# Kernel tuning notes

Hardware: AMD Instinct MI355X
Metric: run time of the kernel (lower is better)

Reference implementation:

```python
"""Two-layer bidirectional hybrid encoder trunk (parallel gated branches).

Inputs: x (BATCH, SEQ, D_MODEL) float32 plus learned parameters (per-layer tensors stacked on a leading DEPTH axis).
Output: (BATCH, SEQ, D_MODEL).

16 learned meta tokens are prepended (positions 0..15). Each layer: RMSNorm -> one combined input projection whose
columns feed three parallel token mixers plus their SiLU gate paths plus the per-branch sigmoid merge gates:
  A) Hyena order-2 gated two-sided long convolution (implicit filters, FFT convolution, width-3 short convs)
  B) FNet Fourier mixing: real part of the 2-D DFT over (positions, group channels), 4 channel groups
  C) 2-D neighbourhood attention on the 64-wide token grid (min(8,ROWS) x 16 window, 2-D relative bias)
     plus the 16 meta tokens as always-visible keys
Each branch output * SiLU(gate) -> projection to D_MODEL -> * sigmoid(merge gate) -> sum -> output projection -> residual.
A final RMSNorm is applied and the meta tokens are dropped.
"""
import math
import numpy as np
import jax
import jax.numpy as jnp
from jax import lax

D_MODEL = 2048
BATCH = 1
SEQ = 16384
DEPTH = 2

N_META = 16
GRID_W = 64
C_HY = 1024
HY_ORDER = 2
HY_EMB = 33
HY_HID = 64
SHORT_K = 3
C_FN = 1024
FN_GROUPS = 4
C_NA = 1024
NA_HEADS = 16
NA_HEAD_DIM = C_NA // NA_HEADS
NA_KH_MAX = 8
NA_KW = 16
NA_QB = 16
NA_KU = 32
N_BRANCH = 3
EPS = 1e-6
NEG_INF = -1e30
SPLIT_SIZES = ((HY_ORDER + 1) * C_HY, C_HY, C_FN, C_FN, 3 * C_NA, C_NA, N_BRANCH * D_MODEL)
N_IN = sum(SPLIT_SIZES)


def rmsnorm(x, g):
    xf = x.astype(jnp.float32)
    y = xf * lax.rsqrt(jnp.mean(xf * xf, axis=-1, keepdims=True) + EPS)
    return (y * g.astype(jnp.float32)).astype(x.dtype)


def short_conv(x, w, b):
    L = x.shape[1]
    p = SHORT_K // 2
    xp = jnp.pad(x, ((0, 0), (p, p), (0, 0)))
    y = xp[:, 0:L] * w[0]
    for j in range(1, SHORT_K):
        y = y + xp[:, j:j + L] * w[j]
    return y + b


def hyena_filters(L, w1, b1, w2, b2, w3, b3, w4, freq, decay):
    f32 = jnp.float32
    t = jnp.linspace(0.0, 1.0, L, dtype=f32)[:, None]
    bands = (HY_EMB - 1) // 2
    w = 2.0 * math.pi * jnp.arange(L, dtype=f32)[:, None] / L
    f = jnp.linspace(1e-4, bands - 1, bands, dtype=f32)[None, :]
    z = jnp.concatenate([t, jnp.cos(f * w), -jnp.sin(f * w)], axis=-1)
    fr = freq.astype(f32)
    h = jnp.sin(fr * (z @ w1.astype(f32) + b1.astype(f32)))
    h = jnp.sin(fr * (h @ w2.astype(f32) + b2.astype(f32)))
    h = jnp.sin(fr * (h @ w3.astype(f32) + b3.astype(f32)))
    h = (h @ w4.astype(f32)).reshape(L, HY_ORDER, 2, C_HY)
    h = h * jnp.exp(-t[:, :, None, None] * jnp.abs(decay.astype(f32)))
    hf = h[:, :, 0]
    hb = h[:, :, 1]
    k = jnp.concatenate([hf, jnp.zeros((1, HY_ORDER, C_HY), f32), hb[1:][::-1]], axis=0)
    return jnp.fft.rfft(k, axis=0)


def fftconv(v, kf, skip):
    L = v.shape[1]
    vf = jnp.fft.rfft(v.astype(jnp.float32), n=2 * L, axis=1)
    y = jnp.fft.irfft(vf * kf[None], n=2 * L, axis=1)[:, :L]
    return y + v.astype(jnp.float32) * skip.astype(jnp.float32)


def hyena_mixer(u, x1, x2, kf, skip):
    z = fftconv(u, kf[:, 0], skip[0])
    z = x1.astype(jnp.float32) * z
    z = fftconv(z, kf[:, 1], skip[1])
    z = x2.astype(jnp.float32) * z
    return z.astype(u.dtype)


def fourier_mixer(xb):
    B, L, C = xb.shape
    xg = xb.astype(jnp.float32).reshape(B, L, FN_GROUPS, C // FN_GROUPS)
    y = jnp.fft.fft2(xg, axes=(1, 3), norm='ortho').real
    return y.reshape(B, L, C).astype(xb.dtype)


def na_tables(rows):
    kh = min(NA_KH_MAX, rows)
    rs = np.clip(np.arange(rows) - kh // 2, 0, rows - kh)
    cs = np.clip(np.arange(GRID_W) - NA_KW // 2, 0, GRID_W - NA_KW)
    ncb = GRID_W // NA_QB
    cu = np.clip(np.arange(ncb) * NA_QB - NA_KW // 2, 0, GRID_W - NA_KU)
    col_idx = cu[:, None] + np.arange(NA_KU)[None, :]
    qcol = np.arange(ncb)[:, None] * NA_QB + np.arange(NA_QB)[None, :]
    kcol = col_idx[:, None, :]
    qcs = cs[qcol][:, :, None]
    mask = (kcol >= qcs) & (kcol < qcs + NA_KW)
    dc_idx = np.clip(kcol - qcol[:, :, None] + NA_KW - 1, 0, 2 * NA_KW - 2)
    return kh, rs, col_idx, mask, dc_idx


def neighborhood_attention(q, k, v, rpb, meta_bias):
    B, Lt, _ = q.shape
    n = Lt - N_META
    rows = n // GRID_W
    kh, rs, col_idx, mask, dc_idx = na_tables(rows)
    H, dh = NA_HEADS, NA_HEAD_DIM
    scale = dh ** -0.5
    f32 = jnp.float32

    def heads(t):
        return t.reshape(B, Lt, H, dh).transpose(0, 2, 1, 3)

    qh, kh_, vh = heads(q), heads(k), heads(v)
    q_m, k_m, v_m = qh[:, :, :N_META], kh_[:, :, :N_META], vh[:, :, :N_META]

    def grid(t):
        return t[:, :, N_META:].reshape(B, H, rows, GRID_W, dh)

    q_g, k_g, v_g = grid(qh), grid(kh_), grid(vh)
    mb = meta_bias.astype(f32)
    rpb32 = rpb.astype(f32)

    s_m = jnp.einsum('bhqd,bhmd->bhqm', q_m, k_m).astype(f32) * scale + mb[None, :, None, :]
    o_m = jnp.einsum('bhqm,bhmd->bhqd', jax.nn.softmax(s_m, axis=-1).astype(v.dtype), v_m)

    ncb = GRID_W // NA_QB

    def row(args):
        q_r, r, r0 = args
        kb = lax.dynamic_slice_in_dim(k_g, r0, kh, axis=2)[:, :, :, col_idx]
        vb = lax.dynamic_slice_in_dim(v_g, r0, kh, axis=2)[:, :, :, col_idx]
        qb = q_r.reshape(B, H, ncb, NA_QB, dh)
        s_g = jnp.einsum('bhnqd,bhrnkd->bhnqrk', qb, kb).astype(f32) * scale
        dr = r0 + jnp.arange(kh, dtype=jnp.int32) - r + (NA_KH_MAX - 1)
        bias = jnp.take(rpb32, dr, axis=1)[:, :, dc_idx]
        s_g = s_g + bias.transpose(0, 2, 3, 1, 4)[None]
        s_g = jnp.where(mask[:, :, None, :], s_g, NEG_INF)
        s_x = jnp.einsum('bhnqd,bhmd->bhnqm', qb, k_m).astype(f32) * scale + mb[None, :, None, None, :]
        s = jnp.concatenate([s_g.reshape(B, H, ncb, NA_QB, kh * NA_KU), s_x], axis=-1)
        p = jax.nn.softmax(s, axis=-1).astype(v.dtype)
        p_g = p[..., :kh * NA_KU].reshape(B, H, ncb, NA_QB, kh, NA_KU)
        p_x = p[..., kh * NA_KU:]
        o = jnp.einsum('bhnqrk,bhrnkd->bhnqd', p_g, vb) + jnp.einsum('bhnqm,bhmd->bhnqd', p_x, v_m)
        return o.reshape(B, H, GRID_W, dh)

    o_rows = lax.map(row, (jnp.moveaxis(q_g, 2, 0), jnp.arange(rows, dtype=jnp.int32),
                           jnp.asarray(rs, dtype=jnp.int32)))
    o_g = jnp.moveaxis(o_rows, 0, 2).reshape(B, H, n, dh)
    o = jnp.concatenate([o_m, o_g], axis=2)
    return o.transpose(0, 2, 1, 3).reshape(B, Lt, C_NA)


def mixer_layer(h, norm_g, w_in, conv_w, conv_b, w1, b1, w2, b2, w3, b3, w4, freq, decay, skip,
                rpb, meta_bias, w_a, w_b, w_c, w_out):
    L = h.shape[1]
    xn = rmsnorm(h, norm_g)
    z = xn @ w_in
    idx = [int(i) for i in np.cumsum(SPLIT_SIZES)[:-1]]
    hy_in, hy_gate, fn_in, fn_gate, qkv, na_gate, merge = jnp.split(z, idx, axis=-1)
    hy_in = short_conv(hy_in, conv_w, conv_b)
    u, x1, x2 = jnp.split(hy_in, HY_ORDER + 1, axis=-1)
    kf = hyena_filters(L, w1, b1, w2, b2, w3, b3, w4, freq, decay)
    y_a = hyena_mixer(u, x1, x2, kf, skip) * jax.nn.silu(hy_gate)
    y_b = fourier_mixer(fn_in) * jax.nn.silu(fn_gate)
    q, k, v = jnp.split(qkv, 3, axis=-1)
    y_c = neighborhood_attention(q, k, v, rpb, meta_bias) * jax.nn.silu(na_gate)
    g_a, g_b, g_c = jnp.split(jax.nn.sigmoid(merge), N_BRANCH, axis=-1)
    m = g_a * (y_a @ w_a) + g_b * (y_b @ w_b) + g_c * (y_c @ w_c)
    return h + m @ w_out


def setup_inputs(seed: int = 0) -> dict:
    key = jax.random.key(seed)
    ks = jax.random.split(key, 24)

    def nrm(k, shape, std):
        return std * jax.random.normal(k, shape, jnp.float32)

    L = SEQ + N_META
    decay0 = jnp.linspace(math.log(1e-2) / 1.5, math.log(1e-2) / 0.3, C_HY, dtype=jnp.float32)
    return {
        'x': nrm(ks[0], (BATCH, SEQ, D_MODEL), 1.0),
        'meta_tokens': nrm(ks[1], (N_META, D_MODEL), 1.0),
        'norm_g': 1.0 + nrm(ks[2], (DEPTH, D_MODEL), 0.02),
        'w_in': nrm(ks[3], (DEPTH, D_MODEL, N_IN), D_MODEL ** -0.5),
        'hy_conv_w': nrm(ks[4], (DEPTH, SHORT_K, (HY_ORDER + 1) * C_HY), SHORT_K ** -0.5),
        'hy_conv_b': nrm(ks[5], (DEPTH, (HY_ORDER + 1) * C_HY), 0.02),
        'hy_flt_w1': nrm(ks[6], (DEPTH, HY_EMB, HY_HID), HY_EMB ** -0.5),
        'hy_flt_b1': nrm(ks[7], (DEPTH, HY_HID), 0.1),
        'hy_flt_w2': nrm(ks[8], (DEPTH, HY_HID, HY_HID), HY_HID ** -0.5),
        'hy_flt_b2': nrm(ks[9], (DEPTH, HY_HID), 0.1),
        'hy_flt_w3': nrm(ks[10], (DEPTH, HY_HID, HY_HID), HY_HID ** -0.5),
        'hy_flt_b3': nrm(ks[11], (DEPTH, HY_HID), 0.1),
        'hy_flt_w4': nrm(ks[12], (DEPTH, HY_HID, HY_ORDER * 2 * C_HY), 0.5 * L ** -0.5),
        'hy_flt_freq': 1.0 + nrm(ks[13], (DEPTH, HY_HID), 0.1),
        'hy_decay': jnp.broadcast_to(decay0, (DEPTH, HY_ORDER, 2, C_HY)) + nrm(ks[14], (DEPTH, HY_ORDER, 2, C_HY), 0.1),
        'hy_skip': nrm(ks[15], (DEPTH, HY_ORDER, C_HY), 0.5),
        'na_rpb': nrm(ks[16], (DEPTH, NA_HEADS, 2 * NA_KH_MAX - 1, 2 * NA_KW - 1), 0.1),
        'na_meta_bias': nrm(ks[17], (DEPTH, NA_HEADS, N_META), 0.1),
        'w_branch_a': nrm(ks[18], (DEPTH, C_HY, D_MODEL), C_HY ** -0.5),
        'w_branch_b': nrm(ks[19], (DEPTH, C_FN, D_MODEL), C_FN ** -0.5),
        'w_branch_c': nrm(ks[20], (DEPTH, C_NA, D_MODEL), C_NA ** -0.5),
        'w_out': nrm(ks[21], (DEPTH, D_MODEL, D_MODEL), D_MODEL ** -0.5),
        'final_g': 1.0 + nrm(ks[22], (D_MODEL,), 0.02),
    }


def reference(x, meta_tokens, norm_g, w_in, hy_conv_w, hy_conv_b, hy_flt_w1, hy_flt_b1, hy_flt_w2,
              hy_flt_b2, hy_flt_w3, hy_flt_b3, hy_flt_w4, hy_flt_freq, hy_decay, hy_skip, na_rpb,
              na_meta_bias, w_branch_a, w_branch_b, w_branch_c, w_out, final_g):
    B = x.shape[0]
    meta = jnp.broadcast_to(meta_tokens[None].astype(x.dtype), (B, N_META, D_MODEL))
    h = jnp.concatenate([meta, x], axis=1)
    for i in range(DEPTH):
        h = mixer_layer(h, norm_g[i], w_in[i], hy_conv_w[i], hy_conv_b[i],
                        hy_flt_w1[i], hy_flt_b1[i], hy_flt_w2[i], hy_flt_b2[i], hy_flt_w3[i], hy_flt_b3[i],
                        hy_flt_w4[i], hy_flt_freq[i], hy_decay[i], hy_skip[i],
                        na_rpb[i], na_meta_bias[i], w_branch_a[i], w_branch_b[i], w_branch_c[i], w_out[i])
    return rmsnorm(h, final_g)[:, N_META:]
```

## Files before the change

kernel.hip:

```cpp
#include <hip/hip_runtime.h>
#include <hip/hip_cooperative_groups.h>
#include <cstdio>
namespace cg = cooperative_groups;

#define LAS __attribute__((address_space(3)))
typedef unsigned short bf16_t;
typedef short bf16x8 __attribute__((ext_vector_type(8)));
typedef float f32x4 __attribute__((ext_vector_type(4)));
typedef unsigned u32x4 __attribute__((ext_vector_type(4)));
typedef unsigned u32x2 __attribute__((ext_vector_type(2)));

constexpr int L_TOK = 16400, LP = 16640, DM = 2048, NIN = 16384, NMETA = 16, NMAIN = 16384;
constexpr int FN1 = 164, FN2 = 100, FN1P = 192, PROWS = FN2 * FN1P;
constexpr int NTHREADS = 512, LDS_PHASE_BYTES = 155648, LDS_BYTES = LDS_PHASE_BYTES + 16;

constexpr size_t SZ_H = (size_t)LP * DM * 4, SZ_XN = (size_t)LP * DM * 2, SZ_XNP = (size_t)PROWS * DM * 2;
constexpr size_t OFF_H = 0;
constexpr size_t OFF_XN = OFF_H + SZ_H;
constexpr size_t OFF_XNP = OFF_XN + SZ_XN;
constexpr size_t OFF_A1 = OFF_XN;
constexpr size_t SZ_A1 = (size_t)FN1 * 1024 * 2 * 128 * 2;
constexpr size_t OFF_HYOUT = OFF_A1 + SZ_A1;
constexpr size_t SZ_HYOUT = (size_t)1024 * LP * 2;
static_assert(OFF_HYOUT + SZ_HYOUT <= OFF_XNP + SZ_XNP, "alias overflow");
// ... 50 lines not shown
__device__ __forceinline__ int perm32(int rho) { const int n = rho >> 4, i = rho & 15; return 8 * (i >> 2) + 4 * n + (i & 3); }

struct Unit { int pm, pn, aux; size_t offA, offB; };
struct Gemm { const char* base; int lda, ldb, nt, ksplit; long jumpA, jumpB; };

__device__ __forceinline__ void tile_map(int wgid, int nM, int nN, int& pm, int& pn) {
    const int nwg = nM * nN;
    { const int q = nwg / 8, r = nwg % 8, xcd = wgid % 8, off = wgid / 8; wgid = (xcd < r ? xcd * (q + 1) : r * (q + 1) + (xcd - r) * q) + off; }
    const int nig = 8 * nN, gid = wgid / nig, fm = gid * 8, gsz = (nM - fm) < 8 ? (nM - fm) : 8;
    pm = fm + ((wgid % nig) % gsz); pn = (wgid % nig) / gsz;
}

template <class Epi, class Sched>
__device__ __forceinline__ void gemm_phase(LAS unsigned char* lds, const Gemm g, const Sched& S, const Epi& E) {
    const int tid = opaque_tid(), wid = __builtin_amdgcn_readfirstlane(tid >> 6), lane = tid & 63, wr = wid >> 2, wc = wid & 3, fr = lane & 15, fq = lane >> 4;
    const int nt = g.nt;
    unsigned voffA[2], voffB[2];
#pragma unroll
    for (int i = 0; i < 2; ++i) { int R, C; stage_rc(tid * 16 + i * 8192, R, C); const int Rb = (R & ~31) + perm32(R & 31);
        voffA[i] = (unsigned)(R * g.lda + C) * 2u; voffB[i] = (unsigned)(Rb * g.ldb + C) * 2u; }
    const size_t kstep = (size_t)(BK * 2);
    const size_t hstepA = (size_t)HALF * g.lda * 2, hstepB = (size_t)HALF * g.ldb * 2;
    const unsigned ldsw = (unsigned)wid * 1024u;
    const int aoff = lds_byte(wr * 64 + fr, fq * 8), boff = lds_byte(wc * 32 + fr, fq * 8);
#define PG8_KA(p, t) ((p) + (size_t)(t) * kstep + ((t) >= g.ksplit ? g.jumpA : 0l))
#define PG8_KB(p, t) ((p) + (size_t)(t) * kstep + ((t) >= g.ksplit ? g.jumpB : 0l))
#define PG8_SA(b, h) (((b) * 2 + (h)) * HTB)
#define PG8_SB(b, h) ((4 + (b) * 2 + (h)) * HTB)
#define PG8_STAGE(bufoff, gbase, voff) do { _Pragma("unroll") for (int _i = 0; _i < 2; ++_i) \
        __builtin_amdgcn_global_load_lds((const unsigned*)((const char*)(gbase) + (voff)[_i]), (LAS unsigned*)(lds + (bufoff) + ldsw + _i * 8192), 16, 0, 0); } while (0)
#define PG8_LDA(dst, b, h) do { _Pragma("unroll") for (int m = 0; m < 4; ++m) _Pragma("unroll") for (int k = 0; k < 2; ++k) dst[m][k] = *(const LAS bf16x8*)(lds + PG8_SA(b, h) + aoff + m * 2048 + k * 1024); } while (0)
#define PG8_LDB(dst, b, h) do { _Pragma("unroll") for (int n = 0; n < 2; ++n) _Pragma("unroll") for (int k = 0; k < 2; ++k) dst[n][k] = *(const LAS bf16x8*)(lds + PG8_SB(b, h) + boff + n * 2048 + k * 1024); } while (0)
#define PG8_MMA(ai, bj, At, Bt) do { __builtin_amdgcn_s_setprio(1); _Pragma("unroll") for (int m = 0; m < 4; ++m) _Pragma("unroll") for (int n = 0; n < 2; ++n) _Pragma("unroll") for (int k = 0; k < 2; ++k) \
        acc[ai][bj][m][n] = __builtin_amdgcn_mfma_f32_16x16x32_bf16(Bt[n][k], At[m][k], acc[ai][bj][m][n], 0, 0, 0); __builtin_amdgcn_s_setprio(0); } while (0)
#define PG8_WAIT_V(n) asm volatile("s_waitcnt vmcnt(" #n ")" ::: "memory")
#define PG8_WAIT_L(n) asm volatile("s_waitcnt lgkmcnt(" #n ")" ::: "memory")
#define PG8_BAR __builtin_amdgcn_s_barrier()
#define PG8_SCHED __builtin_amdgcn_sched_barrier(0)
    Unit cur, nxt; int ui = 0;
    if (!S.next(0, cur)) return;
    f32x4 acc[2][2][4][2];
#pragma unroll
    for (int a = 0; a < 2; ++a)
#pragma unroll
        for (int b = 0; b < 2; ++b)
#pragma unroll
            for (int m = 0; m < 4; ++m)
#pragma unroll
                for (int n = 0; n < 2; ++n) acc[a][b][m][n] = (f32x4){0.f, 0.f, 0.f, 0.f};
    bf16x8 At[4][2], B0[2][2], B1[2][2];
    const char* cA = g.base + cur.offA; const char* cB = g.base + cur.offB;
    PG8_STAGE(PG8_SB(0, 0), cB, voffB); PG8_STAGE(PG8_SA(0, 0), cA, voffA); PG8_STAGE(PG8_SB(0, 1), cB + hstepB, voffB); PG8_STAGE(PG8_SA(0, 1), cA + hstepA, voffA);
    if (wr == 1) PG8_BAR;
    PG8_WAIT_V(4); PG8_BAR;
    PG8_STAGE(PG8_SB(1, 0), PG8_KB(cB, 1), voffB); PG8_STAGE(PG8_SA(1, 0), PG8_KA(cA, 1), voffA); PG8_STAGE(PG8_SB(1, 1), PG8_KB(cB, 1) + hstepB, voffB);
    PG8_WAIT_V(6); PG8_BAR;
    for (;;) {
        const bool has_next = S.next(ui + 1, nxt);
        const char* nA = has_next ? g.base + nxt.offA : cA; const char* nB = has_next ? g.base + nxt.offB : cB;
        for (int t = 0; t < nt; t += 2) {
            const bool last = (t == nt - 2);
            const char* a1 = PG8_KA(cA, t + 1);
            const char* a2 = last ? nA : PG8_KA(cA, t + 2); const char* b2 = last ? nB : PG8_KB(cB, t + 2);
            const char* a3 = last ? PG8_KA(nA, 1) : PG8_KA(cA, t + 3); const char* b3 = last ? PG8_KB(nB, 1) : PG8_KB(cB, t + 3);
            PG8_LDB(B0, 0, 0); PG8_SCHED; PG8_LDA(At, 0, 0); PG8_STAGE(PG8_SA(1, 1), a1 + hstepA, voffA);
            PG8_WAIT_L(8); PG8_BAR; PG8_WAIT_L(0); PG8_MMA(0, 0, At, B0); PG8_BAR; PG8_SCHED;
            PG8_LDB(B1, 0, 1); PG8_STAGE(PG8_SB(0, 0), b2, voffB);
            PG8_BAR; PG8_WAIT_L(0); PG8_MMA(0, 1, At, B1); PG8_BAR;
            PG8_LDA(At, 0, 1); PG8_STAGE(PG8_SA(0, 0), a2, voffA);
            PG8_BAR; PG8_WAIT_L(0); PG8_MMA(1, 0, At, B0); PG8_BAR; PG8_SCHED;
            PG8_STAGE(PG8_SB(0, 1), b2 + hstepB, voffB);
            PG8_WAIT_V(6); PG8_BAR; PG8_MMA(1, 1, At, B1); PG8_BAR;
            PG8_LDB(B0, 1, 0); PG8_SCHED; PG8_LDA(At, 1, 0); PG8_STAGE(PG8_SA(0, 1), a2 + hstepA, voffA);
            PG8_WAIT_L(8); PG8_BAR; PG8_WAIT_L(0); PG8_MMA(0, 0, At, B0); PG8_BAR; PG8_SCHED;
            PG8_LDB(B1, 1, 1); PG8_STAGE(PG8_SB(1, 0), b3, voffB);
            PG8_BAR; PG8_WAIT_L(0); PG8_MMA(0, 1, At, B1); PG8_BAR;
            PG8_LDA(At, 1, 1); PG8_STAGE(PG8_SA(1, 0), a3, voffA);
            PG8_BAR; PG8_WAIT_L(0); PG8_MMA(1, 0, At, B0); PG8_BAR; PG8_SCHED;
            PG8_STAGE(PG8_SB(1, 1), b3 + hstepB, voffB);
            PG8_WAIT_V(6); PG8_BAR; PG8_MMA(1, 1, At, B1); PG8_BAR;
        }
        E(acc, cur, wr, wc, fr, fq);
        if (!has_next) break;
#pragma unroll
        for (int a = 0; a < 2; ++a)
#pragma unroll
            for (int b = 0; b < 2; ++b)
#pragma unroll
                for (int m = 0; m < 4; ++m)
#pragma unroll
                    for (int n = 0; n < 2; ++n) acc[a][b][m][n] = (f32x4){0.f, 0.f, 0.f, 0.f};
        cur = nxt; cA = nA; cB = nB; ++ui;
    }
    PG8_WAIT_V(0);
    if (wr == 0) PG8_BAR;
    PG8_BAR;
#undef PG8_KA
#undef PG8_KB
#undef PG8_SA
#undef PG8_SB
#undef PG8_STAGE
#undef PG8_LDA
#undef PG8_LDB
#undef PG8_MMA
#undef PG8_WAIT_V
#undef PG8_WAIT_L
#undef PG8_BAR
#undef PG8_SCHED
}
}
using pg8::Unit; using pg8::Gemm;
#define ACC_T const f32x4 (&acc)[2][2][4][2]

enum { K_TOK = 0, K_HYIN = 1, K_F0 = 2, K_FNA = 3, K_FNB = 4, K_BR = 5, K_OUT = 6, K_IN = 7 };
struct SchedAny {
    int kind, G, c;
    __device__ __forceinline__ bool next(int i, Unit& u) const {
        const long Lx = (long)i * G + c;
        switch (kind) {
        case K_IN: {
            if (Lx < 3120) { int pn; pg8::tile_map((int)Lx, 65, 48, u.pm, pn); u.pn = pn < 4 ? 12 + pn : 16 + pn; u.aux = K_TOK;
                u.offA = OFF_XN + (size_t)u.pm * 256 * DM * 2; u.offB = OFF_WT + (size_t)u.pn * 256 * DM * 2; return true; }
            if (Lx < 3900) { pg8::tile_map((int)Lx - 3120, 12, 65, u.pm, u.pn); u.aux = K_HYIN;
                u.offA = OFF_WT + (size_t)u.pm * 256 * DM * 2; u.offB = OFF_XN + (size_t)u.pn * 256 * DM * 2; return true; }
            if (Lx < 4200) { pg8::tile_map((int)Lx - 3900, 4, 75, u.pm, u.pn); u.aux = K_F0;
                u.offA = OFF_WEFF + (size_t)u.pm * 256 * DM * 2; u.offB = OFF_XNP + (size_t)u.pn * 256 * DM * 2; return true; }
            return false; }
        case K_TOK: {
            if (Lx >= 65l * 48) return false; int pn; pg8::tile_map((int)Lx, 65, 48, u.pm, pn); u.pn = pn < 4 ? 12 + pn : 16 + pn; u.aux = 0;
            u.offA = OFF_XN + (size_t)u.pm * 256 * DM * 2; u.offB = OFF_WT + (size_t)u.pn * 256 * DM * 2; return true; }
        case K_HYIN: {
            if (Lx >= 12l * 65) return false; pg8::tile_map((int)Lx, 12, 65, u.pm, u.pn); u.aux = 0;
            u.offA = OFF_WT + (size_t)u.pm * 256 * DM * 2; u.offB = OFF_XN + (size_t)u.pn * 256 * DM * 2; return true; }
        case K_F0: {
            if (Lx >= 8l * 75) return false; pg8::tile_map((int)Lx, 8, 75, u.pm, u.pn); u.aux = 0;
            u.offA = OFF_WEFF + (size_t)u.pm * 256 * DM * 2; u.offB = OFF_XNP + (size_t)u.pn * 256 * DM * 2; return true; }
        case K_FNA: {
            if (Lx >= 2l * 400) return false; pg8::tile_map((int)Lx, 2, 400, u.pm, u.pn); u.aux = 0;
            u.offA = OFF_FA + (size_t)u.pm * 256 * 384 * 2; u.offB = OFF_ZT + (size_t)u.pn * 256 * FN1P * 2; return true; }
        case K_FNB: {
            if (Lx >= 164l * 4) return false; u.aux = (int)(Lx >> 2); u.pm = 0; u.pn = (int)(Lx & 3);
            u.offA = OFF_FB + (size_t)u.aux * 256 * 256 * 2; u.offB = OFF_A1 + (size_t)u.aux * 1024 * 256 * 2 + (size_t)u.pn * 256 * 256 * 2; return true; }
        case K_BR: {
            const int T = (i / 3) * G + c; if (T >= 64 * 8) return false; const int br = i % 3; pg8::tile_map(T, 64, 8, u.pm, u.pn); u.aux = br;
            u.offA = OFF_GATE + (size_t)br * SZ_GATE + (size_t)u.pm * 256 * 1024 * 2; u.offB = OFF_WA + (size_t)br * SZ_WBR + (size_t)u.pn * 256 * 1024 * 2; return true; }
        default: {
            if (Lx >= 64l * 8) return false; pg8::tile_map((int)Lx, 64, 8, u.pm, u.pn); u.aux = 0;
            u.offA = OFF_M + (size_t)u.pm * 256 * DM * 2; u.offB = OFF_WO + (size_t)u.pn * 256 * DM * 2; return true; }
        }
    }
};
#define ROWFENCE asm volatile("" ::: "memory")
#define HARDFENCE do { asm volatile("" ::: "memory"); __builtin_amdgcn_sched_barrier(0); } while (0)
struct EpiAny {
    int kind; unsigned char* ws; int layer; const float* xin; const float* metain;
    __device__ __forceinline__ void operator()(ACC_T, const Unit& u, int wr, int wc, int fr, int fq) const {
        const int rl0 = wr * 64 + fr, cl0 = wc * 32 + 8 * fq;
        const int ek = kind == K_IN ? u.aux : kind;
        if (ek == K_TOK) {
            const int t = u.pn; unsigned char* dst; unsigned ld; int c0, act;
            if (t < 16)      { dst = ws + OFF_GATE;               ld = 1024; c0 = (t - 12) * 256; act = 1; }
            else if (t < 24) { dst = ws + OFF_GATE + SZ_GATE;     ld = 1024; c0 = (t - 20) * 256; act = 1; }
            else if (t < 36) { dst = ws + OFF_QKV;                ld = 3072; c0 = (t - 24) * 256; act = 0; }
            else if (t < 40) { dst = ws + OFF_GATE + 2 * SZ_GATE; ld = 1024; c0 = (t - 36) * 256; act = 1; }
            else             { dst = ws + OFF_MERGE;              ld = 6144; c0 = (t - 40) * 256; act = 2; }
#pragma unroll
            for (int ai = 0; ai < 2; ++ai)
#pragma unroll
                for (int m = 0; m < 4; ++m) { const unsigned row = (unsigned)(u.pm * 256 + ai * 128 + m * 16 + rl0);
#pragma unroll
                    for (int bj = 0; bj < 2; ++bj) { const unsigned off = (row * ld + (unsigned)(c0 + bj * 128 + cl0)) * 2u; f32x4 v0 = acc[ai][bj][m][0], v1 = acc[ai][bj][m][1];
                        if (act == 1) {
#pragma unroll
                            for (int j = 0; j < 4; ++j) { v0[j] = silu_f(v0[j]); v1[j] = silu_f(v1[j]); } }
                        else if (act == 2) {
#pragma unroll
                            for (int j = 0; j < 4; ++j) { v0[j] = sigm_f(v0[j]); v1[j] = sigm_f(v1[j]); } }
                        u32x4 w; w.x = cvt_pk_bf16(v0[0], v0[1]); w.y = cvt_pk_bf16(v0[2], v0[3]); w.z = cvt_pk_bf16(v1[0], v1[1]); w.w = cvt_pk_bf16(v1[2], v1[3]);
                        *(u32x4*)(dst + off) = w; }
                    ROWFENCE; }
        } else if (ek == K_HYIN) {
            unsigned char* dst = ws + OFF_HYIN; const unsigned ld = LP;
#pragma unroll
            for (int ai = 0; ai < 2; ++ai)
#pragma unroll
                for (int m = 0; m < 4; ++m) { const unsigned row = (unsigned)(u.pm * 256 + ai * 128 + m * 16 + rl0);
#pragma unroll
                    for (int bj = 0; bj < 2; ++bj) { const unsigned off = (row * ld + (unsigned)(u.pn * 256 + bj * 128 + cl0)) * 2u; const f32x4 v0 = acc[ai][bj][m][0], v1 = acc[ai][bj][m][1];
                        u32x4 w; w.x = cvt_pk_bf16(v0[0], v0[1]); w.y = cvt_pk_bf16(v0[2], v0[3]); w.z = cvt_pk_bf16(v1[0], v1[1]); w.w = cvt_pk_bf16(v1[2], v1[3]);
                        *(u32x4*)(dst + off) = w; }
                    ROWFENCE; }
        } else if (ek == K_F0) {
            int rlx = rl0, clx = cl0; asm volatile("" : "+v"(rlx), "+v"(clx));
            unsigned char* dst = ws + OFF_ZT; const int g = u.pm; const unsigned colb0 = (unsigned)(u.pn * 256 + clx) * 2u;
#pragma unroll
            for (int ai = 0; ai < 2; ++ai)
#pragma unroll
                for (int m = 0; m < 4; ++m) { const int j = ai * 128 + m * 16 + rlx; const int part = j <= 128 ? 0 : 1; const int cp = j - 128 * part;
                    const unsigned o1 = (unsigned)(part * 1024 + g * 256 + cp) * (unsigned)(PROWS * 2) + colb0;
                    const bool mir = cp >= 1 && cp <= 127; const bool zim = part == 0 && !mir;
                    const unsigned o2 = (unsigned)((mir ? part : 1) * 1024 + g * 256 + (mir ? 256 - cp : cp)) * (unsigned)(PROWS * 2) + colb0;
                    const unsigned sgn = part == 1 ? 0x80008000u : 0u, msk = zim ? 0u : 0xffffffffu;
#pragma unroll
                    for (int bj = 0; bj < 2; ++bj) { const f32x4 v0 = acc[ai][bj][m][0], v1 = acc[ai][bj][m][1];
                        u32x4 w; w.x = cvt_pk_bf16(v0[0], v0[1]); w.y = cvt_pk_bf16(v0[2], v0[3]); w.z = cvt_pk_bf16(v1[0], v1[1]); w.w = cvt_pk_bf16(v1[2], v1[3]);
                        *(u32x4*)(dst + o1 + bj * 256) = w;
                        u32x4 wm; wm.x = (w.x ^ sgn) & msk; wm.y = (w.y ^ sgn) & msk; wm.z = (w.z ^ sgn) & msk; wm.w = (w.w ^ sgn) & msk;
                        *(u32x4*)(dst + o2 + bj * 256) = wm; }
                    ROWFENCE; }
        } else if (ek == K_FNA) {
            unsigned char* dst = ws + OFF_A1;
#pragma unroll
            for (int ai = 0; ai < 2; ++ai)
#pragma unroll
                for (int m = 0; m < 4; ++m) { const int k1 = ai * 128 + m * 16 + rl0;
                    if (k1 < FN1) {
#pragma unroll
                        for (int bj = 0; bj < 2; ++bj)
#pragma unroll
                            for (int n = 0; n < 2; ++n) { const int col = u.pn * 256 + bj * 128 + cl0 + 4 * n; const int ch = col / FN2, l2 = col - ch * FN2; const f32x4 v = acc[ai][bj][m][n];
                                u32x2 w; w.x = cvt_pk_bf16(v[0], v[1]); w.y = cvt_pk_bf16(v[2], v[3]);
                                *(u32x2*)(dst + ((unsigned)((k1 * 1024 + ch) * 2 + u.pm) * 128u + (unsigned)l2) * 2u) = w; } }
                    ROWFENCE; }
        } else if (ek == K_FNB) {
            unsigned char* dst = ws + OFF_GATE + SZ_GATE; const float scale = 1.0f / sqrtf((float)L_TOK * 256.0f);
#pragma unroll
            for (int ai = 0; ai < 2; ++ai)
#pragma unroll
                for (int m = 0; m < 4; ++m) { const int k2 = ai * 128 + m * 16 + rl0;
                    if (k2 < FN2) { const unsigned row = (unsigned)(u.aux + FN1 * k2);
#pragma unroll
                        for (int bj = 0; bj < 2; ++bj) { const unsigned off = (row * 1024u + (unsigned)(u.pn * 256 + bj * 128 + cl0)) * 2u; const u32x4 g = *(const u32x4*)(dst + off);
                            const f32x4 v0 = acc[ai][bj][m][0] * scale, v1 = acc[ai][bj][m][1] * scale;
                            u32x4 w; w.x = cvt_pk_bf16(v0[0] * lo_bf(g.x), v0[1] * hi_bf(g.x)); w.y = cvt_pk_bf16(v0[2] * lo_bf(g.y), v0[3] * hi_bf(g.y));
                            w.z = cvt_pk_bf16(v1[0] * lo_bf(g.z), v1[1] * hi_bf(g.z)); w.w = cvt_pk_bf16(v1[2] * lo_bf(g.w), v1[3] * hi_bf(g.w));
                            *(u32x4*)(dst + off) = w; } }
                    ROWFENCE; }
        } else if (ek == K_BR) {
            unsigned char* dst = ws + OFF_M; const unsigned char* mg = ws + OFF_MERGE; const int br = u.aux;
#pragma unroll
            for (int ai = 0; ai < 2; ++ai) { u32x4 gq[4][2], oq[4][2];
#pragma unroll
                for (int m = 0; m < 4; ++m) { const unsigned row = (unsigned)(u.pm * 256 + ai * 128 + m * 16 + rl0);
#pragma unroll
                    for (int bj = 0; bj < 2; ++bj) { const unsigned col = (unsigned)(u.pn * 256 + bj * 128 + cl0);
                        gq[m][bj] = *(const u32x4*)(mg + (row * 6144u + (unsigned)br * 2048u + col) * 2u);
                        if (br > 0) oq[m][bj] = *(const u32x4*)(dst + (row * (unsigned)DM + col) * 2u); else oq[m][bj] = (u32x4){0u, 0u, 0u, 0u}; } }
#pragma unroll
                for (int m = 0; m < 4; ++m) { const unsigned row = (unsigned)(u.pm * 256 + ai * 128 + m * 16 + rl0);
#pragma unroll
                    for (int bj = 0; bj < 2; ++bj) { const unsigned col = (unsigned)(u.pn * 256 + bj * 128 + cl0); const unsigned off = (row * (unsigned)DM + col) * 2u;
                        const u32x4 g = gq[m][bj], o = oq[m][bj]; const f32x4 v0 = acc[ai][bj][m][0], v1 = acc[ai][bj][m][1];
                        const float r0 = v0[0] * lo_bf(g.x) + lo_bf(o.x), r1 = v0[1] * hi_bf(g.x) + hi_bf(o.x), r2 = v0[2] * lo_bf(g.y) + lo_bf(o.y), r3 = v0[3] * hi_bf(g.y) + hi_bf(o.y);
                        const float r4 = v1[0] * lo_bf(g.z) + lo_bf(o.z), r5 = v1[1] * hi_bf(g.z) + hi_bf(o.z), r6 = v1[2] * lo_bf(g.w) + lo_bf(o.w), r7 = v1[3] * hi_bf(g.w) + hi_bf(o.w);
                        u32x4 w; w.x = cvt_pk_bf16(r0, r1); w.y = cvt_pk_bf16(r2, r3); w.z = cvt_pk_bf16(r4, r5); w.w = cvt_pk_bf16(r6, r7);
                        *(u32x4*)(dst + off) = w; } }
                ROWFENCE; }
        } else {
            unsigned char* dst = ws + OFF_H;
#pragma unroll
            for (int ai = 0; ai < 2; ++ai) { f32x4 oq[4][2][2];
#pragma unroll
                for (int m = 0; m < 4; ++m) { const unsigned row = (unsigned)(u.pm * 256 + ai * 128 + m * 16 + rl0);
                    const float* srow = layer == 0 ? (row < (unsigned)NMETA ? metain + (size_t)row * DM : xin + (size_t)(row - NMETA) * DM) : (const float*)(dst + (size_t)row * DM * 4);
#pragma unroll
                    for (int bj = 0; bj < 2; ++bj) { const unsigned col = (unsigned)(u.pn * 256 + bj * 128 + cl0); oq[m][bj][0] = *(const f32x4*)(srow + col); oq[m][bj][1] = *(const f32x4*)(srow + col + 4); } }
#pragma unroll
                for (int m = 0; m < 4; ++m) { const unsigned row = (unsigned)(u.pm * 256 + ai * 128 + m * 16 + rl0);
#pragma unroll
                    for (int bj = 0; bj < 2; ++bj) { const unsigned off = (row * (unsigned)DM + (unsigned)(u.pn * 256 + bj * 128 + cl0)) * 4u;
                        *(f32x4*)(dst + off) = oq[m][bj][0] + acc[ai][bj][m][0]; *(f32x4*)(dst + off + 16) = oq[m][bj][1] + acc[ai][bj][m][1]; } }
                ROWFENCE; }
        }
    }
};

__device__ void phase_prep0(const Params& p, unsigned char* smem) {
    const int tid = opaque_tid(), bid = blockIdx.x, G = gridDim.x;
    const size_t gtid = (size_t)bid * NTHREADS + tid, gstride = (size_t)G * NTHREADS;
    { bf16_t* fa = (bf16_t*)(p.ws + OFF_FA);
      for (size_t i = gtid; i < (size_t)512 * 384; i += gstride) { const int row = (int)(i / 384), col = (int)(i % 384); const int po = row >> 8, k1 = row & 255, pi = col / 192, l1 = col % 192; float v = 0.f;
          if (k1 < FN1 && l1 < FN1) { const int r = (k1 * l1) % FN1; const float a = 2.0f * (float)r / (float)FN1; const float cs = cospif(a), sn = sinpif(a);
              v = (po == 0) ? (pi == 0 ? cs : sn) : (pi == 0 ? -sn : cs); }
          fa[i] = f2bf(v); } }
    { bf16_t* fb = (bf16_t*)(p.ws + OFF_FB);
      for (size_t i = gtid; i < (size_t)FN1 * 65536; i += gstride) { const int k1 = (int)(i >> 16), k2 = (int)((i >> 8) & 255), kk = (int)(i & 255), part = kk >> 7, l2 = kk & 127; float v = 0.f;
          if (k2 < FN2 && l2 < FN2) { const int lp = k1 + FN1 * k2; const int r = (l2 * lp) % L_TOK; const float a = 2.0f * (float)r / (float)L_TOK; v = part == 0 ? cospif(a) : sinpif(a); }
          fb[i] = f2bf(v); } }
    { float* w1s = (float*)smem;
      float* w2s = w1s + 33 * 64;
      float* w3s = w2s + 64 * 64;
      const int lane = tid & 63, wv = tid >> 6;
      for (int layer = 0; layer < 2; ++layer) {
          __syncthreads();
          for (int i = tid; i < 33 * 64; i += NTHREADS) w1s[i] = p.f_w1[layer * 33 * 64 + i];
          for (int i = tid; i < 64 * 64; i += NTHREADS) { w2s[i] = p.f_w2[layer * 4096 + i]; w3s[i] = p.f_w3[layer * 4096 + i]; }
          __syncthreads();
          const float b1 = p.f_b1[layer * 64 + lane], b2 = p.f_b2[layer * 64 + lane], b3 = p.f_b3[layer * 64 + lane], fr = p.f_freq[layer * 64 + lane];
          bf16_t* h3 = (bf16_t*)(p.ws + OFF_H3) + (size_t)layer * L_TOK * 64;
          for (int lag = bid * 8 + wv; lag < L_TOK; lag += G * 8) {
              const float tt = (float)lag / (float)(L_TOK - 1); const float w = 6.283185307179586f * (float)lag / (float)L_TOK;
              float z = 0.f;
              if (lane == 0) z = tt;
              else if (lane < 33) { const int j = (lane - 1) & 15; const float f = 1e-4f + (float)j * ((15.0f - 1e-4f) / 15.0f); const float a = f * w; z = lane < 17 ? cosf(a) : -sinf(a); }
              float a1 = b1;
#pragma unroll 3
              for (int i = 0; i < 33; ++i) a1 += __shfl(z, i) * w1s[i * 64 + lane];
              const float h1 = sinf(fr * a1);
              float a2 = b2;
#pragma unroll 8
              for (int i = 0; i < 64; ++i) a2 += __shfl(h1, i) * w2s[i * 64 + lane];
              const float h2 = sinf(fr * a2);
              float a3 = b3;
#pragma unroll 8
              for (int i = 0; i < 64; ++i) a3 += __shfl(h2, i) * w3s[i * 64 + lane];
              h3[(size_t)lag * 64 + lane] = f2bf(sinf(fr * a3));
          }
      }
      __syncthreads(); }
}

__device__ void convert_matrix(const float* __restrict__ src, int K, int N, bf16_t* __restrict__ dst, int kshift  , int total, float* tile  ) {
    const int tid = opaque_tid(), G = gridDim.x; const int kl0 = tid >> 4, n4 = (tid & 15) * 4, nl = tid >> 3, k8 = (tid & 7) * 8;
    f32x4 pv0 = (f32x4){0.f, 0.f, 0.f, 0.f}, pv1 = pv0;
    int t = blockIdx.x;
    if (t < total) { const int kt = t & ((1 << kshift) - 1), nt_ = t >> kshift; const float* s = src + (size_t)(kt * 64 + kl0) * N + nt_ * 64 + n4; pv0 = *(const f32x4*)s; pv1 = *(const f32x4*)(s + (size_t)32 * N); }
    int buf = 0;
    for (; t < total; t += G) { float* tl = tile + buf * (64 * 65); const int kt = t & ((1 << kshift) - 1), nt_ = t >> kshift;
        tl[kl0 * 65 + n4] = pv0[0]; tl[kl0 * 65 + n4 + 1] = pv0[1]; tl[kl0 * 65 + n4 + 2] = pv0[2]; tl[kl0 * 65 + n4 + 3] = pv0[3];
        tl[(32 + kl0) * 65 + n4] = pv1[0]; tl[(32 + kl0) * 65 + n4 + 1] = pv1[1]; tl[(32 + kl0) * 65 + n4 + 2] = pv1[2]; tl[(32 + kl0) * 65 + n4 + 3] = pv1[3];
        { const int tn = t + G; if (tn < total) { const int kt2 = tn & ((1 << kshift) - 1), nt2 = tn >> kshift; const float* s = src + (size_t)(kt2 * 64 + kl0) * N + nt2 * 64 + n4; pv0 = *(const f32x4*)s; pv1 = *(const f32x4*)(s + (size_t)32 * N); } }
        __syncthreads();
        u32x4 w; w.x = cvt_pk_bf16(tl[(k8 + 0) * 65 + nl], tl[(k8 + 1) * 65 + nl]); w.y = cvt_pk_bf16(tl[(k8 + 2) * 65 + nl], tl[(k8 + 3) * 65 + nl]);
        w.z = cvt_pk_bf16(tl[(k8 + 4) * 65 + nl], tl[(k8 + 5) * 65 + nl]); w.w = cvt_pk_bf16(tl[(k8 + 6) * 65 + nl], tl[(k8 + 7) * 65 + nl]);
        *(u32x4*)(dst + (size_t)(nt_ * 64 + nl) * K + kt * 64 + k8) = w;
        buf ^= 1; }
    __syncthreads();
}

__device__ void phase_p1(const Params& p, int layer, unsigned char* smem) {
    const int tid = opaque_tid(), bid = blockIdx.x, G = gridDim.x;
    float* tile = (float*)smem;
    { const float* win = p.w_in + (size_t)layer * DM * NIN;
      convert_matrix(win, DM, NIN, (bf16_t*)(p.ws + OFF_WT), 5, 32 * 256, tile);
      for (int br = 0; br < 3; ++br) { const float* wsrc = (br == 0 ? p.w_a : br == 1 ? p.w_b : p.w_c) + (size_t)layer * 1024 * DM;
          convert_matrix(wsrc, 1024, DM, (bf16_t*)(p.ws + OFF_WA + br * SZ_WBR), 4, 16 * 32, tile); }
      const float* wo = p.w_out + (size_t)layer * DM * DM;
      convert_matrix(wo, DM, DM, (bf16_t*)(p.ws + OFF_WO), 5, 32 * 32, tile);
      __syncthreads(); }
    { float* tileT = (float*)smem;
      float* ctab = tileT + 256 * 32;
      float* stab = ctab + 256;
      const float* win = p.w_in + (size_t)layer * DM * NIN;
      for (int t = bid; t < 256; t += G) { const int g = t >> 6, k0 = (t & 63) * 32;
          __syncthreads();
          if (tid < 256) { const float a = 2.0f * (float)tid / 256.0f; ctab[tid] = cospif(a); stab[tid] = sinpif(a); }
// ... 527 lines not shown
struct XcdBarrier { unsigned* bar; unsigned x; volatile LAS unsigned* st; };
__device__ __forceinline__ void xcd_barrier_complete(unsigned* bar, unsigned x, unsigned& nloc, unsigned& nx) {
    const unsigned G = gridDim.x * gridDim.y * gridDim.z;
    unsigned sum, cnt, mine, sp = 0u;
    for (;;) {
        sum = 0u; cnt = 0u; mine = 0u;
#pragma unroll
        for (unsigned j = 0; j < 16; ++j) { const unsigned c = xb_ld(&bar[XB_XCNT(j)]); sum += c; cnt += (c > 0u) ? 1u : 0u; mine = (j == x) ? c : mine; }
        if (sum == G) break;
        __builtin_amdgcn_s_sleep(1);
        if ((++sp & 255u) == 0u) { if (xb_ld(&bar[XB_TMO])) break; if (sp > XB_SPIN_CAP) { atomicAdd(&bar[XB_TMO], 1u); break; } }
    }
    nloc = mine > 0u ? mine : 1u; nx = cnt > 0u ? cnt : 1u;
}
__device__ __forceinline__ void xcd_barrier(const XcdBarrier& b) {
    asm volatile("s_waitcnt vmcnt(0)" ::: "memory");
    __syncthreads();
    if (threadIdx.x == 0) {
        unsigned* bar = b.bar;
        __builtin_amdgcn_s_waitcnt(0);
        unsigned nloc = b.st[0], nx = b.st[1];
        if (nloc == 0u) { xcd_barrier_complete(bar, b.x, nloc, nx); b.st[0] = nloc; b.st[1] = nx; }
        const unsigned old = xb_add(&bar[XB_XSUB(b.x)], 1u);
        const unsigned gen = old / nloc;
        if (old + 1u == (gen + 1u) * nloc) {
            __builtin_amdgcn_fence(__ATOMIC_RELEASE, "agent");
            asm volatile("s_waitcnt vmcnt(0)" ::: "memory");
            const unsigned og = xb_add(&bar[XB_TOP], 1u);
            const unsigned tg = og / nx;
            if (og + 1u == (tg + 1u) * nx) xb_add(&bar[XB_TOPGEN], 1u);
            else XB_SPIN(xb_ld(&bar[XB_TOPGEN]) == tg, bar);
            __builtin_amdgcn_fence(__ATOMIC_ACQUIRE, "agent");
            xb_add(&bar[XB_XGEN(b.x)], 1u);
            asm volatile("s_waitcnt vmcnt(0)" ::: "memory");
        } else {
            XB_SPIN(xb_ld(&bar[XB_XGEN(b.x)]) == gen, bar);
            __builtin_amdgcn_fence(__ATOMIC_ACQUIRE, "agent");
            asm volatile("s_waitcnt vmcnt(0)" ::: "memory");
        }
    }
    __syncthreads();
}

enum { OP_P1 = 0, OP_SYNC, OP_GEMM, OP_NA, OP_HYENA, OP_TRANS, OP_NOP };
__global__ void __launch_bounds__(512, 2) hybrid_fwd(Params p) {
    extern __shared__ __attribute__((aligned(16))) unsigned char smem[];
    cg::grid_group grid = cg::this_grid();
    LAS unsigned char* lds = (LAS unsigned char*)smem;
    const int bid = blockIdx.x, G = gridDim.x;
    XcdBarrier xb; xb.bar = (unsigned*)(p.ws + OFF_BAR); xb.x = xb_xcc_id(); xb.st = (volatile LAS unsigned*)(lds + LDS_PHASE_BYTES);
    if (bid == 0) for (int i = opaque_tid(); i < XCD_BAR_WORDS; i += NTHREADS) xb.bar[i] = 0u;
    if (opaque_tid() == 0) { xb.st[0] = 0u; xb.st[1] = 0u; }
    __syncthreads();
    phase_prep0(p, smem);
    constexpr int NOPS = 17;
#pragma clang loop unroll(disable)
    for (int step = 0; step < 2 * NOPS; ++step) {
        const int layer = step / NOPS, s = step - layer * NOPS;
        int op, kind = 0;
        switch (s) {
        case 0: op = OP_P1; break;
        case 2: op = OP_GEMM; kind = K_IN; break;
        case 3: case 4: op = OP_NOP; break;
        case 6: op = OP_GEMM; kind = K_FNA; break;
        case 7: op = OP_NA; break;
        case 8: op = OP_HYENA; break;
        case 10: op = OP_GEMM; kind = K_FNB; break;
        case 11: op = OP_TRANS; break;
        case 13: op = OP_GEMM; kind = K_BR; break;
        case 15: op = OP_GEMM; kind = K_OUT; break;
        default: op = OP_SYNC; break;
        }
        if (op == OP_NOP) { }
        else if (op == OP_SYNC) { if (step == 1) { grid.sync(); if (opaque_tid() == 0) (void)xb_add(&xb.bar[XB_XCNT(xb.x)], 1u); } else xcd_barrier(xb); }
        else if (op == OP_GEMM) {
            Gemm g; g.base = (const char*)p.ws; g.jumpA = 0; g.jumpB = 0;
            switch (kind) {
            case K_FNA: g.lda = 384; g.ldb = FN1P; g.nt = 6; g.ksplit = 3; g.jumpB = (long)((size_t)1024 * PROWS * 2) - 384l; break;
            case K_FNB: g.lda = 256; g.ldb = 256; g.nt = 4; g.ksplit = 4; break;
            case K_BR:  g.lda = 1024; g.ldb = 1024; g.nt = 16; g.ksplit = 16; break;
            default:    g.lda = DM; g.ldb = DM; g.nt = 32; g.ksplit = 32; break;
            }
            SchedAny S{kind, G, bid}; EpiAny E{kind, p.ws, layer, p.x, p.meta};
            pg8::gemm_phase(lds, g, S, E);
            if (kind == K_BR) mini_branch(p); else if (kind == K_OUT) mini_out(p, layer);
        }
        else if (op == OP_P1) { phase_p1(p, layer, smem); }
        else if (op == OP_NA) { na_phase(p, layer, smem); if (bid == G - 1) na_meta_unit(p, layer); }
        else if (op == OP_HYENA) { unsigned char* scrD = (unsigned char*)p.out + (size_t)bid * HSD_STRIDE; unsigned char* scrW = p.ws + WS_END + (size_t)bid * HSW_STRIDE;
            hyena_filters(p, layer, smem, scrD, scrW);
#pragma clang loop unroll(disable)
            for (int q = 0; q < 4; ++q) hyena_unit(p, layer, q, smem, scrD, scrW); }
        else { transpose_phase(p, smem); }
    }
    phase_final(p);
}

extern "C" void kernel_launch(void* const* d_in, const int* in_sizes, int n_in, void* d_out, int out_size, void* d_ws, size_t ws_size, hipStream_t stream) {
    static int grid_blocks = 0;
    if (grid_blocks == 0) {
        if (n_in != 23 || ws_size < WS_END2) { fprintf(stderr, "kernel_launch: need 23 inputs and %zu bytes of workspace (got %d, %zu)\n", (size_t)WS_END2, n_in, ws_size); grid_blocks = -1; return; }
        int dev = 0, cus = 0, per_cu = 0;
        hipGetDevice(&dev); hipDeviceGetAttribute(&cus, hipDeviceAttributeMultiprocessorCount, dev);
        if (hipFuncSetAttribute((const void*)hybrid_fwd, hipFuncAttributeMaxDynamicSharedMemorySize, LDS_BYTES) != hipSuccess) { fprintf(stderr, "kernel_launch: hipFuncSetAttribute failed\n"); grid_blocks = -1; return; }
        hipOccupancyMaxActiveBlocksPerMultiprocessor(&per_cu, (const void*)hybrid_fwd, NTHREADS, LDS_BYTES);
        if (per_cu < 1) per_cu = 1;
        grid_blocks = cus * per_cu;
        if (grid_blocks > 256) grid_blocks = 256;
        if (grid_blocks != 256) { fprintf(stderr, "kernel_launch: this kernel needs 256 co-resident workgroups (got %d)\n", grid_blocks); grid_blocks = -1; return; }
    }
    if (grid_blocks < 0) return;
    Params p{};
    const float** f = (const float**)&p;
    for (int i = 0; i < 23; ++i) f[i] = (const float*)d_in[i];
    p.out = (float*)d_out; p.ws = (unsigned char*)d_ws;
    void* args[] = {&p};
    hipError_t e = hipLaunchCooperativeKernel((const void*)hybrid_fwd, dim3(grid_blocks), dim3(NTHREADS), args, LDS_BYTES, stream);
    if (e != hipSuccess) fprintf(stderr, "cooperative launch failed: %s (grid %d)\n", hipGetErrorString(e), grid_blocks);
}
```

Before: 5.356 ms.

## Accumulate branch projections in registers across branches with rescaled merge gates

The branch-projection GEMM epilogue no longer round-trips the partial merged output through global memory after each branch. Accumulators are kept across the three consecutive branch units of a tile. Each epilogue rescales them by gate_br / gate_{br+1}, so after the last branch they hold the gate-weighted sum, which is then written once as bf16. This removes two bf16 stores and two loads of the merged tile per tile, but adds reciprocal math per element and relies on dividing by sigmoid gates that are clamped away from zero.

```diff
diff --git a/kernel.hip b/kernel.hip
--- a/kernel.hip
+++ b/kernel.hip
@@ -156,6 +156,7 @@
         }
         E(acc, cur, wr, wc, fr, fq);
         if (!has_next) break;
+        { const float zf = E.keep(cur) ? 1.0f : 0.0f;
 #pragma unroll
         for (int a = 0; a < 2; ++a)
 #pragma unroll
@@ -163,7 +164,7 @@
 #pragma unroll
                 for (int m = 0; m < 4; ++m)
 #pragma unroll
-                    for (int n = 0; n < 2; ++n) acc[a][b][m][n] = (f32x4){0.f, 0.f, 0.f, 0.f};
+                    for (int n = 0; n < 2; ++n) acc[a][b][m][n] *= zf; }
         cur = nxt; cA = nA; cB = nB; ++ui;
     }
     PG8_WAIT_V(0);
@@ -184,7 +185,7 @@
 }
 }
 using pg8::Unit; using pg8::Gemm;
-#define ACC_T const f32x4 (&acc)[2][2][4][2]
+#define ACC_T f32x4 (&acc)[2][2][4][2]
 
 enum { K_TOK = 0, K_HYIN = 1, K_F0 = 2, K_FNA = 3, K_FNB = 4, K_BR = 5, K_OUT = 6, K_IN = 7 };
 struct SchedAny {
@@ -228,6 +229,7 @@
 #define HARDFENCE do { asm volatile("" ::: "memory"); __builtin_amdgcn_sched_barrier(0); } while (0)
 struct EpiAny {
     int kind; unsigned char* ws; int layer; const float* xin; const float* metain;
+    __device__ __forceinline__ bool keep(const Unit&) const { return false; }
     __device__ __forceinline__ void operator()(ACC_T, const Unit& u, int wr, int wc, int fr, int fq) const {
         const int rl0 = wr * 64 + fr, cl0 = wc * 32 + 8 * fq;
         const int ek = kind == K_IN ? u.aux : kind;
@@ -310,26 +312,6 @@
                             w.z = cvt_pk_bf16(v1[0] * lo_bf(g.z), v1[1] * hi_bf(g.z)); w.w = cvt_pk_bf16(v1[2] * lo_bf(g.w), v1[3] * hi_bf(g.w));
                             *(u32x4*)(dst + off) = w; } }
                     ROWFENCE; }
-        } else if (ek == K_BR) {
-            unsigned char* dst = ws + OFF_M; const unsigned char* mg = ws + OFF_MERGE; const int br = u.aux;
-#pragma unroll
-            for (int ai = 0; ai < 2; ++ai) { u32x4 gq[4][2], oq[4][2];
-#pragma unroll
-                for (int m = 0; m < 4; ++m) { const unsigned row = (unsigned)(u.pm * 256 + ai * 128 + m * 16 + rl0);
-#pragma unroll
-                    for (int bj = 0; bj < 2; ++bj) { const unsigned col = (unsigned)(u.pn * 256 + bj * 128 + cl0);
-                        gq[m][bj] = *(const u32x4*)(mg + (row * 6144u + (unsigned)br * 2048u + col) * 2u);
-                        if (br > 0) oq[m][bj] = *(const u32x4*)(dst + (row * (unsigned)DM + col) * 2u); else oq[m][bj] = (u32x4){0u, 0u, 0u, 0u}; } }
-#pragma unroll
-                for (int m = 0; m < 4; ++m) { const unsigned row = (unsigned)(u.pm * 256 + ai * 128 + m * 16 + rl0);
-#pragma unroll
-                    for (int bj = 0; bj < 2; ++bj) { const unsigned col = (unsigned)(u.pn * 256 + bj * 128 + cl0); const unsigned off = (row * (unsigned)DM + col) * 2u;
-                        const u32x4 g = gq[m][bj], o = oq[m][bj]; const f32x4 v0 = acc[ai][bj][m][0], v1 = acc[ai][bj][m][1];
-                        const float r0 = v0[0] * lo_bf(g.x) + lo_bf(o.x), r1 = v0[1] * hi_bf(g.x) + hi_bf(o.x), r2 = v0[2] * lo_bf(g.y) + lo_bf(o.y), r3 = v0[3] * hi_bf(g.y) + hi_bf(o.y);
-                        const float r4 = v1[0] * lo_bf(g.z) + lo_bf(o.z), r5 = v1[1] * hi_bf(g.z) + hi_bf(o.z), r6 = v1[2] * lo_bf(g.w) + lo_bf(o.w), r7 = v1[3] * hi_bf(g.w) + hi_bf(o.w);
-                        u32x4 w; w.x = cvt_pk_bf16(r0, r1); w.y = cvt_pk_bf16(r2, r3); w.z = cvt_pk_bf16(r4, r5); w.w = cvt_pk_bf16(r6, r7);
-                        *(u32x4*)(dst + off) = w; } }
-                ROWFENCE; }
         } else {
             unsigned char* dst = ws + OFF_H;
 #pragma unroll
@@ -346,6 +328,40 @@
                         *(f32x4*)(dst + off) = oq[m][bj][0] + acc[ai][bj][m][0]; *(f32x4*)(dst + off + 16) = oq[m][bj][1] + acc[ai][bj][m][1]; } }
                 ROWFENCE; }
         }
+    }
+};
+
+struct EpiBr {
+    unsigned char* ws;
+    __device__ __forceinline__ bool keep(const Unit& u) const { return u.aux < 2; }
+    __device__ __forceinline__ void operator()(ACC_T, const Unit& u, int wr, int wc, int fr, int fq) const {
+        const int rl0 = wr * 64 + fr, cl0 = wc * 32 + 8 * fq;
+            unsigned char* dst = ws + OFF_M; const unsigned char* mg = ws + OFF_MERGE; const int br = u.aux;
+#pragma unroll
+            for (int ai = 0; ai < 2; ++ai)
+#pragma unroll
+              for (int mh = 0; mh < 4; mh += 2) { u32x4 gn[2][2], gd[2][2];
+#pragma unroll
+                for (int mm = 0; mm < 2; ++mm) { const unsigned row = (unsigned)(u.pm * 256 + ai * 128 + (mh + mm) * 16 + rl0);
+#pragma unroll
+                    for (int bj = 0; bj < 2; ++bj) { const unsigned col = (unsigned)(u.pn * 256 + bj * 128 + cl0);
+                        gn[mm][bj] = *(const u32x4*)(mg + (row * 6144u + (unsigned)br * 2048u + col) * 2u);
+                        if (br < 2) gd[mm][bj] = *(const u32x4*)(mg + (row * 6144u + (unsigned)(br + 1) * 2048u + col) * 2u); else gd[mm][bj] = (u32x4){0x3f803f80u, 0x3f803f80u, 0x3f803f80u, 0x3f803f80u}; } }
+#pragma unroll
+                for (int mm = 0; mm < 2; ++mm) { const int m = mh + mm; const unsigned row = (unsigned)(u.pm * 256 + ai * 128 + m * 16 + rl0);
+#pragma unroll
+                    for (int bj = 0; bj < 2; ++bj) { const u32x4 g = gn[mm][bj], d = gd[mm][bj];
+                        const float s0 = lo_bf(g.x) * __builtin_amdgcn_rcpf(fmaxf(lo_bf(d.x), 1e-30f)), s1 = hi_bf(g.x) * __builtin_amdgcn_rcpf(fmaxf(hi_bf(d.x), 1e-30f));
+                        const float s2 = lo_bf(g.y) * __builtin_amdgcn_rcpf(fmaxf(lo_bf(d.y), 1e-30f)), s3 = hi_bf(g.y) * __builtin_amdgcn_rcpf(fmaxf(hi_bf(d.y), 1e-30f));
+                        const float s4 = lo_bf(g.z) * __builtin_amdgcn_rcpf(fmaxf(lo_bf(d.z), 1e-30f)), s5 = hi_bf(g.z) * __builtin_amdgcn_rcpf(fmaxf(hi_bf(d.z), 1e-30f));
+                        const float s6 = lo_bf(g.w) * __builtin_amdgcn_rcpf(fmaxf(lo_bf(d.w), 1e-30f)), s7 = hi_bf(g.w) * __builtin_amdgcn_rcpf(fmaxf(hi_bf(d.w), 1e-30f));
+                        f32x4 v0 = acc[ai][bj][m][0], v1 = acc[ai][bj][m][1];
+                        v0[0] *= s0; v0[1] *= s1; v0[2] *= s2; v0[3] *= s3; v1[0] *= s4; v1[1] *= s5; v1[2] *= s6; v1[3] *= s7;
+                        acc[ai][bj][m][0] = v0; acc[ai][bj][m][1] = v1;
+                        if (br == 2) { const unsigned col = (unsigned)(u.pn * 256 + bj * 128 + cl0);
+                            u32x4 w; w.x = cvt_pk_bf16(v0[0], v0[1]); w.y = cvt_pk_bf16(v0[2], v0[3]); w.z = cvt_pk_bf16(v1[0], v1[1]); w.w = cvt_pk_bf16(v1[2], v1[3]);
+                            *(u32x4*)(dst + (row * (unsigned)DM + col) * 2u) = w; } } }
+                ROWFENCE; }
     }
 };
 
@@ -1039,7 +1055,7 @@
             default:    g.lda = DM; g.ldb = DM; g.nt = 32; g.ksplit = 32; break;
             }
             SchedAny S{kind, G, bid}; EpiAny E{kind, p.ws, layer, p.x, p.meta};
-            pg8::gemm_phase(lds, g, S, E);
+            if (kind == K_BR) { EpiBr EB{p.ws}; pg8::gemm_phase(lds, g, S, EB); } else pg8::gemm_phase(lds, g, S, E);
             if (kind == K_BR) mini_branch(p); else if (kind == K_OUT) mini_out(p, layer);
         }
         else if (op == OP_P1) { phase_p1(p, layer, smem); }
```

Result: no change. 5.349 ms (-0.1%).
